# Kernel optimization log

Hardware: AMD Instinct MI355X
Metric: run time of the kernel (lower is better)

Reference implementation:

```python
import math
import jax
import jax.numpy as jnp
from jax import lax
import numpy as np

D_MODEL = 1024
BATCH = 4
SEQ = 4096
DEPTH = 2
DEC_BATCH = 128
DEC_SEQ = 1
PAST_LEN = 8192

GDN_HEADS = 4
GDN_DK = 128
GDN_DV = 128
GDN_CHUNK = 64
CONV_W = 4
LRU_WIDTH = 512
LRU_BLOCKS = 8
LRU_BW = LRU_WIDTH // LRU_BLOCKS
LRU_C = 8.0
SWA_HEADS = 16
SWA_KV_HEADS = 4
SWA_HEAD_DIM = 64
SWA_GROUP = SWA_HEADS // SWA_KV_HEADS
WINDOW = 128
REL_BUCKETS = 32
REL_MAX_DIST = 128
PEER_HEADS = 8
PEER_N_KEYS = 128
PEER_N_EXPERTS = PEER_N_KEYS ** 2
PEER_D_QUERY = 256
PEER_D_SUB = PEER_D_QUERY // 2
PEER_TOPK = 16
PEER_BLOCK = 128
DN_ALPHA = (2 * DEPTH) ** 0.25
DN_BETA = (8 * DEPTH) ** -0.25
LN_EPS = 1e-5
N_AB = (DEPTH + 1) // 2
N_C = DEPTH // 2
GDN_QK_W = GDN_HEADS * GDN_DK
GDN_V_W = GDN_HEADS * GDN_DV
GDN_CONV_CH = 2 * GDN_QK_W + GDN_V_W
AB_IN_COLS = GDN_CONV_CH + GDN_V_W + 2 * GDN_HEADS + 2 * LRU_WIDTH
AB_MIX_W = GDN_V_W + LRU_WIDTH
SWA_Q_W = SWA_HEADS * SWA_HEAD_DIM
SWA_KV_W = SWA_KV_HEADS * SWA_HEAD_DIM
C_IN_COLS = SWA_Q_W + 2 * SWA_KV_W


F32 = jnp.float32


def layer_norm(x, g, b):
    xf = x.astype(F32)
    mu = xf.mean(-1, keepdims=True)
    var = jnp.square(xf - mu).mean(-1, keepdims=True)
    return ((xf - mu) * lax.rsqrt(var + LN_EPS) * g + b).astype(x.dtype)


def causal_conv(x, w, buf, bias=None):
    xp = jnp.concatenate([buf.astype(x.dtype), x], axis=1)
    t_len = x.shape[1]
    y = sum(xp[:, i:i + t_len] * w[i] for i in range(CONV_W))
    if bias is not None:
        y = y + bias
    return y, xp[:, -(CONV_W - 1):]


def l2_normalize(x):
    return x * lax.rsqrt(jnp.sum(x * x, axis=-1, keepdims=True) + 1e-6)


def gated_delta_rule(q, k, v, g, beta, s0):
    bsz, t_len, n_h, _ = q.shape
    n_chunks = -(-t_len // GDN_CHUNK)
    pad = n_chunks * GDN_CHUNK - t_len

    def chunks(t):
        t = jnp.pad(t, [(0, 0), (0, pad)] + [(0, 0)] * (t.ndim - 2))
        t = t.reshape((bsz, n_chunks, GDN_CHUNK) + t.shape[2:])
        return jnp.moveaxis(t, 3, 1)

    q, k, v, g, beta = (chunks(t) for t in (q, k, v, g, beta))
    idx = jnp.arange(GDN_CHUNK)
    incl = idx[:, None] >= idx[None, :]
    strict = idx[:, None] > idx[None, :]
    gc = jnp.cumsum(g, axis=-1)
    decay = jnp.exp(jnp.where(incl, gc[..., :, None] - gc[..., None, :], -jnp.inf))
    kb = k * beta[..., None]
    lower = jnp.where(strict, jnp.einsum('bhncd,bhnsd->bhncs', kb, k) * decay, 0.0)
    rhs = jnp.concatenate([v * beta[..., None], kb * jnp.exp(gc)[..., None]], axis=-1)
    sol = lax.linalg.triangular_solve(lower, rhs, left_side=True, lower=True, unit_diagonal=True)
    u, w = sol[..., :GDN_DV], sol[..., GDN_DV:]
    qk = jnp.einsum('bhncd,bhnsd->bhncs', q, k) * decay

    def step(s, inp):
        q_c, k_c, u_c, w_c, gc_c, qk_c = inp
        v_new = u_c - jnp.einsum('bhcd,bhde->bhce', w_c, s)
        o = (jnp.einsum('bhcd,bhde->bhce', q_c * jnp.exp(gc_c)[..., None], s)
             + jnp.einsum('bhcs,bhse->bhce', qk_c, v_new))
        g_last = gc_c[..., -1:]
        s = (s * jnp.exp(g_last)[..., None]
             + jnp.einsum('bhcd,bhce->bhde', k_c * jnp.exp(g_last - gc_c)[..., None], v_new))
        return s, o

    xs = tuple(jnp.moveaxis(t, 2, 0) for t in (q, k, u, w, gc, qk))
    s_last, o = lax.scan(step, s0, xs)
    o = jnp.moveaxis(o, 0, 2).reshape(bsz, n_h, n_chunks * GDN_CHUNK, GDN_DV)[:, :, :t_len]
    return jnp.moveaxis(o, 1, 2), s_last


def _lru_combine(e1, e2):
    return e1[0] * e2[0], e2[0] * e1[1] + e2[1]


def rg_lru(x, h0, w_r, b_r, w_i, b_i, lam):
    bsz, t_len, _ = x.shape
    xf = x.astype(F32)
    xb = xf.reshape(bsz, t_len, LRU_BLOCKS, LRU_BW)
    r = jax.nn.sigmoid(jnp.einsum('btnc,ncd->btnd', xb, w_r).reshape(bsz, t_len, LRU_WIDTH) + b_r)
    i = jax.nn.sigmoid(jnp.einsum('btnc,ncd->btnd', xb, w_i).reshape(bsz, t_len, LRU_WIDTH) + b_i)
    log_a = -LRU_C * r * jax.nn.softplus(-lam.astype(F32))
    a = jnp.exp(log_a)
    b = jnp.sqrt(-jnp.expm1(2.0 * log_a)) * (i * xf)
    b = b.at[:, 0].add(a[:, 0] * h0.astype(F32))
    _, h = lax.associative_scan(_lru_combine, (a, b), axis=1)
    return h, h[:, -1]


def ab_mixer(x, s0, gdn_buf, h0, lru_buf, w_in, gdn_conv_w, gdn_a_log, gdn_dt_bias, gdn_norm_w,
             lru_conv_w, lru_conv_b, lru_w_r, lru_b_r, lru_w_i, lru_b_i, lru_lam, w_out):
    bsz, t_len, _ = x.shape
    proj = x @ w_in
    splits = np.cumsum([GDN_CONV_CH, GDN_V_W, GDN_HEADS, GDN_HEADS, LRU_WIDTH]).tolist()
    qkv, z, a_raw, b_raw, xr, gate = jnp.split(proj, splits, axis=-1)
    qkv, gdn_buf_new = causal_conv(qkv, gdn_conv_w, gdn_buf)
    qkv = jax.nn.silu(qkv).astype(F32)
    q, k, v = jnp.split(qkv, [GDN_QK_W, 2 * GDN_QK_W], axis=-1)
    q = l2_normalize(q.reshape(bsz, t_len, GDN_HEADS, GDN_DK)) * (GDN_DK ** -0.5)
    k = l2_normalize(k.reshape(bsz, t_len, GDN_HEADS, GDN_DK))
    v = v.reshape(bsz, t_len, GDN_HEADS, GDN_DV)
    beta = jax.nn.sigmoid(b_raw.astype(F32))
    g = -jnp.exp(gdn_a_log.astype(F32)) * jax.nn.softplus(a_raw.astype(F32) + gdn_dt_bias)
    o, s_new = gated_delta_rule(q, k, v, g, beta, s0.astype(F32))
    o = o * lax.rsqrt(jnp.mean(o * o, axis=-1, keepdims=True) + 1e-6) * gdn_norm_w
    o = o * jax.nn.silu(z.astype(F32).reshape(bsz, t_len, GDN_HEADS, GDN_DV))
    o_a = o.reshape(bsz, t_len, GDN_V_W).astype(x.dtype)
    xr, lru_buf_new = causal_conv(xr, lru_conv_w, lru_buf, lru_conv_b)
    h, h_last = rg_lru(xr, h0, lru_w_r, lru_b_r, lru_w_i, lru_b_i, lru_lam)
    o_b = (jax.nn.gelu(gate.astype(F32)) * h).astype(x.dtype)
    y = jnp.concatenate([o_a, o_b], axis=-1) @ w_out
    return y, s_new, gdn_buf_new, h_last, lru_buf_new


def t5_bucket(rel):
    n = jnp.maximum(rel, 0)
    exact = REL_BUCKETS // 2
    nf = jnp.maximum(n, 1).astype(F32)
    large = exact + (jnp.log(nf / exact) / math.log(REL_MAX_DIST / exact)
                     * (REL_BUCKETS - exact)).astype(jnp.int32)
    return jnp.where(n < exact, n, jnp.minimum(large, REL_BUCKETS - 1))


def swa_project(x, w_in, b_in):
    bsz, t_len, _ = x.shape
    proj = x @ w_in + b_in
    q, k, v = jnp.split(proj, [SWA_Q_W, SWA_Q_W + SWA_KV_W], axis=-1)
    return (q.reshape(bsz, t_len, SWA_KV_HEADS, SWA_GROUP, SWA_HEAD_DIM),
            k.reshape(bsz, t_len, SWA_KV_HEADS, SWA_HEAD_DIM),
            v.reshape(bsz, t_len, SWA_KV_HEADS, SWA_HEAD_DIM))


def banded_attention(q, k, v, qpos, kpos, rel_bias, sinks):
    n_blk, n_q = qpos.shape
    n_k = kpos.shape[1]
    rel = qpos[:, :, None] - kpos[:, None, :]
    mask = (rel >= 0) & (rel < WINDOW) & (kpos[:, None, :] >= 0)
    bias = rel_bias.astype(F32)[t5_bucket(rel)]
    bias = bias.reshape(n_blk, n_q, n_k, SWA_KV_HEADS, SWA_GROUP).transpose(0, 3, 4, 1, 2)
    logits = (jnp.einsum('bnqhgd,bnkhd->bnhgqk', q.astype(F32), k.astype(F32)) * (SWA_HEAD_DIM ** -0.5)
              + bias[None])
    logits = jnp.where(mask[None, :, None, None], logits, -jnp.inf)
    sink = sinks.astype(F32).reshape(SWA_KV_HEADS, SWA_GROUP)[None, None, :, :, None, None]
    m = jnp.maximum(logits.max(-1, keepdims=True), sink)
    p = jnp.exp(logits - m)
    probs = p / (p.sum(-1, keepdims=True) + jnp.exp(sink - m))
    return jnp.einsum('bnhgqk,bnkhd->bnqhgd', probs, v.astype(F32))


def swa_prompt(x, w_in, b_in, sinks, w_out, b_out, rel_bias):
    bsz, t_len, _ = x.shape
    q, k, v = swa_project(x, w_in, b_in)
    n_blk = t_len // WINDOW

    def key_blocks(t):
        tp = jnp.concatenate([jnp.zeros_like(t[:, :WINDOW]), t], axis=1)
        prev = tp[:, :t_len].reshape((bsz, n_blk, WINDOW) + t.shape[2:])
        cur = tp[:, WINDOW:].reshape((bsz, n_blk, WINDOW) + t.shape[2:])
        return jnp.concatenate([prev, cur], axis=2)

    base = jnp.arange(n_blk)[:, None] * WINDOW
    qpos = base + jnp.arange(WINDOW)[None, :]
    kpos = base - WINDOW + jnp.arange(2 * WINDOW)[None, :]
    qb = q.reshape(bsz, n_blk, WINDOW, SWA_KV_HEADS, SWA_GROUP, SWA_HEAD_DIM)
    o = banded_attention(qb, key_blocks(k), key_blocks(v), qpos, kpos, rel_bias, sinks)
    y = o.reshape(bsz, t_len, SWA_Q_W).astype(x.dtype) @ w_out + b_out
    return y, k[:, -WINDOW:], v[:, -WINDOW:]


def swa_sample(x, k_buf, v_buf, w_in, b_in, sinks, w_out, b_out, rel_bias):
    bsz, t_len, _ = x.shape
    q, k, v = swa_project(x, w_in, b_in)
    wb = k_buf.shape[1]
    kc = jnp.concatenate([k_buf.astype(k.dtype), k], axis=1)
    vc = jnp.concatenate([v_buf.astype(v.dtype), v], axis=1)
    qpos = (PAST_LEN + jnp.arange(t_len))[None, :]
    kpos = (PAST_LEN - wb + jnp.arange(wb + t_len))[None, :]
    o = banded_attention(q[:, None], kc[:, None], vc[:, None], qpos, kpos, rel_bias, sinks)[:, 0]
    y = o.reshape(bsz, t_len, SWA_Q_W).astype(x.dtype) @ w_out + b_out
    return y, kc[:, -wb:], vc[:, -wb:]


def peer(x, w_q, sub_keys, u_tab, v_tab):
    shp = x.shape
    t = x.reshape(-1, D_MODEL)
    n_tok = t.shape[0]
    n_blocks = -(-n_tok // PEER_BLOCK)
    t = jnp.pad(t, ((0, n_blocks * PEER_BLOCK - n_tok), (0, 0)))
# ... rest of the reference not shown
```

## Files before the change

kernel.hip:

```cpp
#include <hip/hip_runtime.h>
#include <hip/hip_cooperative_groups.h>
#include <cstdio>
#include <cstdint>
namespace cg = cooperative_groups;

namespace pg8 {
#define PG8_LAS __attribute__((address_space(3)))
typedef unsigned short bf16_t;
typedef short bf16x8 __attribute__((ext_vector_type(8)));
typedef float f32x4 __attribute__((ext_vector_type(4)));
typedef unsigned u32x4 __attribute__((ext_vector_type(4)));
constexpr int BM = 256, BK = 64, HALF = 128, HTB = HALF * BK * 2  , STAGE_BYTES = 8 * HTB, NXCD = 8, WGM = 8;

__host__ __device__ __forceinline__ int lds_byte(int r, int c) { const int st = (r >> 4) * 2 + (c >> 5), rr = r & 15, cc = c & 31, ob = rr * 64 + cc * 2; return st * 1024 + (ob ^ (((ob >> 9) & 1) << 5)); }
__host__ __device__ __forceinline__ void stage_rc(int b, int& R, int& C) { const int st = b / 1024, sb = b % 1024, swz = sb ^ (((sb >> 9) & 1) << 5); R = (st >> 1) * 16 + swz / 64; C = (st & 1) * 32 + (swz % 64) / 2; }
__host__ __device__ __forceinline__ int perm32(int rho) { const int n = rho >> 4, i = rho & 15; return 8 * (i >> 2) + 4 * n + (i & 3); }

struct Unit { int pm, pn; };
struct Gemm { const bf16_t* A; const bf16_t* Bt; int M, N, K; };

struct StaticOrder {
    int nM, nN, nwg, G, c;
    __host__ __device__ void init(int M, int N, int G_, int c_) { nM = M / BM; nN = N / BM; nwg = nM * nN; G = G_; c = c_; }
    __host__ __device__ bool next(int i, Unit& u) const {
// ... 383 lines not shown
        vv = nv; g = ng; be = nb;
    }
#pragma unroll
    for (int i = 0; i < 8; ++i) Sout[(((size_t)sq * 4 + h) * 128 + kg * 8 + i) * 128 + dv] = S[i];
}

__device__ __forceinline__ void lru_scan(const float* __restrict__ LA, float* __restrict__ LB, const float* __restrict__ h0,
                                         float* __restrict__ hlast, int tok_base, int T, int nseq, int bx) {
    int tx_ = threadIdx.x; asm volatile("" : "+v"(tx_));
    const int idx = bx * NTH + tx_;
    if (idx >= nseq * 512) return;
    const int sq = idx / 512, c = idx % 512;
    float h = h0 ? h0[(size_t)sq * 512 + c] : 0.f;
    const size_t base = ((size_t)tok_base + (size_t)sq * T) * 512 + c;
#pragma unroll 8
    for (int t = 0; t < T; ++t) {
        const size_t o = base + (size_t)t * 512;
        h = LA[o] * h + LB[o];
        LB[o] = h;
    }
    hlast[(size_t)sq * 512 + c] = h;
}

__device__ __forceinline__ void ab_mix(const bf16* __restrict__ PROJ, const float* __restrict__ O, const float* __restrict__ H, const float* __restrict__ P, const float* __restrict__ CIN,
                                       const float* __restrict__ norm_w, bf16* __restrict__ MIX, int vb) {
    int tx_ = threadIdx.x; asm volatile("" : "+v"(tx_));
    const int tid = tx_ & 255, lane = tid & 63, wid = tid >> 6, t = vb * 2 + (tx_ >> 8);
    const bf16* prow = PROJ + (size_t)t * ABN;
    {
        const int h = wid;
        const float o0 = O[(size_t)t * 512 + h * 128 + lane], o1 = O[(size_t)t * 512 + h * 128 + 64 + lane];
        const float ms = wave_sum(o0 * o0 + o1 * o1) * (1.0f / 128.0f);
        const float sc = rsqrtf(ms + 1e-6f);
        MIX[(size_t)t * 1024 + h * 128 + lane] = (bf16)f2bf(o0 * sc * norm_w[lane] * siluf_(bf2f(prow[C_Z + h * 128 + lane])));
        MIX[(size_t)t * 1024 + h * 128 + 64 + lane] = (bf16)f2bf(o1 * sc * norm_w[64 + lane] * siluf_(bf2f(prow[C_Z + h * 128 + 64 + lane])));
    }
    for (int c = tid; c < 512; c += 256) {
        float hv = H[(size_t)t * 512 + c];
        if (t < NP) hv += P[(size_t)t * 512 + c] * CIN[(size_t)(t >> 6) * 512 + c];
        MIX[(size_t)t * 1024 + 512 + c] = (bf16)f2bf(geluf_(bf2f(prow[C_GATE + c])) * hv);
    }
}

__device__ __forceinline__ void ln_res_w(const float* __restrict__ xrow, const bf16* __restrict__ yrow, const float* __restrict__ g, const float* __restrict__ bta,
                                         float* __restrict__ orow, bf16* __restrict__ obrow, int lane) {
    f32x4 v[4]; float s = 0.f;
#pragma unroll
    for (int j = 0; j < 4; ++j) { const f32x4 x4 = ((const f32x4*)xrow)[lane + 64 * j]; const v2u yb = ((const v2u*)yrow)[lane + 64 * j];
        const f32x4 y4 = (f32x4){bflo(yb.x), bfhi(yb.x), bflo(yb.y), bfhi(yb.y)}; v[j] = x4 * ALPHA + y4; s += (v[j].x + v[j].y) + (v[j].z + v[j].w); }
    const float mean = wave_sum(s) * (1.0f / 1024.0f); float q = 0.f;
#pragma unroll
    for (int j = 0; j < 4; ++j) { v[j] = v[j] - mean; q += (v[j].x * v[j].x + v[j].y * v[j].y) + (v[j].z * v[j].z + v[j].w * v[j].w); }
    const float rs = rsqrtf(wave_sum(q) * (1.0f / 1024.0f) + LN_EPS);
#pragma unroll
    for (int j = 0; j < 4; ++j) {
        const f32x4 g4 = ((const f32x4*)g)[lane + 64 * j], b4 = ((const f32x4*)bta)[lane + 64 * j];
        const f32x4 o = v[j] * rs * g4 + b4;
        ((f32x4*)orow)[lane + 64 * j] = o;
        v2u ob; ob.x = pk2(o.x, o.y); ob.y = pk2(o.z, o.w);
        ((v2u*)obrow)[lane + 64 * j] = ob;
    }
}

__device__ __forceinline__ void peer_topk(const bf16* __restrict__ Q, const float* __restrict__ keys, int* __restrict__ EXP, float* __restrict__ GATE,
                                          int tg, int h, float* smem) {
    const int tid = threadIdx.x, cn = tid & 255, c = cn >> 7, n = cn & 127, th = tid >> 8;
    float (*sq)[256] = (float (*)[256])smem;
    float (*ss)[257] = (float (*)[257])(smem + 32 * 256);
    float (*tvs)[2][16] = (float (*)[2][16])(smem + 32 * 256 + 32 * 257 + 32);
    int (*tis)[2][16] = (int (*)[2][16])(smem + 32 * 256 + 32 * 257 + 32 + 1024);
    for (int i = tid; i < 32 * 256; i += NTH) {
        const int tk = i >> 8, col = i & 255;
        sq[tk][col] = bf2f(Q[(size_t)(tg * 32 + tk) * 2048 + h * 256 + col]);
    }
    __syncthreads();
    float acc[16];
#pragma unroll
    for (int i = 0; i < 16; ++i) acc[i] = 0.f;
    const float* krow = keys + (((size_t)h * 2 + c) * 128 + n) * 128;
    for (int d4 = 0; d4 < 32; ++d4) {
        const float4 kv = *(const float4*)(krow + d4 * 4);
// ... 248 lines not shown
#pragma unroll
    for (int w = 0; w < 8; ++w) var += sred[w];
    const float rs = rsqrtf(var * (1.0f / 1024.0f) + LN_EPS);
    const float o0 = d0 * rs * g[tid * 2] + bta[tid * 2], o1 = d1 * rs * g[tid * 2 + 1] + bta[tid * 2 + 1];
    *(float2*)(orow + tid * 2) = make_float2(o0, o1);
    if (obrow) *(unsigned*)(obrow + tid * 2) = pk2(o0, o1);
    __syncthreads();
}

__device__ __forceinline__ void row_to_fp8_sliced(const float* __restrict__ xrow, unsigned char* __restrict__ tab, int r, float* __restrict__ scale, int lane) {
    f32x4 v[4]; float am = 0.f;
#pragma unroll
    for (int j = 0; j < 4; ++j) { v[j] = *(const f32x4*)(xrow + lane * 16 + j * 4); am = fmaxf(am, fmaxf(fmaxf(fabsf(v[j].x), fabsf(v[j].y)), fmaxf(fabsf(v[j].z), fabsf(v[j].w)))); }
    am = wave_max(am);
    const float s = am > 0.f ? am * (1.0f / 448.0f) : 1.0f, inv = 1.0f / s;
    v4u o; unsigned w;
    w = 0u; w = __builtin_amdgcn_cvt_pk_fp8_f32(v[0].x * inv, v[0].y * inv, w, false); w = __builtin_amdgcn_cvt_pk_fp8_f32(v[0].z * inv, v[0].w * inv, w, true); o.x = w;
    w = 0u; w = __builtin_amdgcn_cvt_pk_fp8_f32(v[1].x * inv, v[1].y * inv, w, false); w = __builtin_amdgcn_cvt_pk_fp8_f32(v[1].z * inv, v[1].w * inv, w, true); o.y = w;
    w = 0u; w = __builtin_amdgcn_cvt_pk_fp8_f32(v[2].x * inv, v[2].y * inv, w, false); w = __builtin_amdgcn_cvt_pk_fp8_f32(v[2].z * inv, v[2].w * inv, w, true); o.z = w;
    w = 0u; w = __builtin_amdgcn_cvt_pk_fp8_f32(v[3].x * inv, v[3].y * inv, w, false); w = __builtin_amdgcn_cvt_pk_fp8_f32(v[3].z * inv, v[3].w * inv, w, true); o.w = w;
    *(v4u*)(tab + ((size_t)(lane >> 3) * 16384 + r) * 128 + (lane & 7) * 16) = o;
    if (lane == 0) *scale = s;
}
__device__ __forceinline__ void peer_u_pass(const float* __restrict__ xrow, const int* __restrict__ exr, const unsigned char* __restrict__ U8x, float* __restrict__ pd, int x, int lane) {
    const int e8 = lane >> 3, c = lane & 7;
    f32x2_t xp[8];
#pragma unroll
    for (int j = 0; j < 4; ++j) { const f32x4 t = *(const f32x4*)(xrow + x * 128 + c * 16 + j * 4); xp[j * 2] = (f32x2_t){t.x, t.y}; xp[j * 2 + 1] = (f32x2_t){t.z, t.w}; }
    const __amdgpu_buffer_rsrc_t ursrc = __builtin_amdgcn_make_buffer_rsrc((void*)U8x, 0, 16384 * 128, 0x00020000);
    v4u wa[8], wb[8];
    float d[16];
    int ids[16];
#pragma unroll
    for (int j = 0; j < 4; ++j) { const v4u t = *(const v4u*)(exr + e8 * 16 + j * 4); ids[j * 4 + 0] = (int)t.x; ids[j * 4 + 1] = (int)t.y; ids[j * 4 + 2] = (int)t.z; ids[j * 4 + 3] = (int)t.w; }
#pragma unroll
    for (int g = 0; g < 8; ++g) wa[g] = __builtin_amdgcn_raw_buffer_load_b128(ursrc, ids[g] * 128 + c * 16, 0, 0);
#pragma unroll
    for (int g = 0; g < 8; ++g) wb[g] = __builtin_amdgcn_raw_buffer_load_b128(ursrc, ids[8 + g] * 128 + c * 16, 0, 0);
#define PU_DOT1(w_, k_) do { a_ = __builtin_elementwise_fma(__builtin_amdgcn_cvt_pk_f32_fp8((w_), false), xp[(k_) * 2], a_); a_ = __builtin_elementwise_fma(__builtin_amdgcn_cvt_pk_f32_fp8((w_), true), xp[(k_) * 2 + 1], a_); } while (0)
#pragma unroll
    for (int g = 0; g < 8; ++g) { f32x2_t a_ = (f32x2_t){0.f, 0.f}; PU_DOT1(wa[g].x, 0); PU_DOT1(wa[g].y, 1); PU_DOT1(wa[g].z, 2); PU_DOT1(wa[g].w, 3); d[g] = a_.x + a_.y; }
#pragma unroll
    for (int g = 0; g < 8; ++g) { f32x2_t a_ = (f32x2_t){0.f, 0.f}; PU_DOT1(wb[g].x, 0); PU_DOT1(wb[g].y, 1); PU_DOT1(wb[g].z, 2); PU_DOT1(wb[g].w, 3); d[8 + g] = a_.x + a_.y; }
#pragma unroll
    for (int g = 0; g < 16; ++g) { d[g] += DPPF(d[g], 0xB1, 0xf); d[g] += DPPF(d[g], 0x4E, 0xf); d[g] += DPPF(d[g], 0x141, 0xf); }
    if (c == 0) {
#pragma unroll
        for (int j = 0; j < 4; ++j) *(f32x4*)(pd + e8 * 16 + j * 4) = (f32x4){d[j * 4 + 0], d[j * 4 + 1], d[j * 4 + 2], d[j * 4 + 3]};
    }
}
#define PV_LOAD(VB, grp) do { _Pragma("unroll") for (int i_ = 0; i_ < 4; ++i_) { const int e_ = (grp) * 4 + i_; \
// ... 111 lines not shown
    for (int g = 0; g < 8; ++g) wb[g] = __builtin_amdgcn_raw_buffer_load_b128(vrsrc, ids[8 + g] * 128 + c * 16, 0, 0);
#pragma unroll
    for (int j = 0; j < 2; ++j) { const f32x4 t = *(const f32x4*)(cfr + e8 * 16 + j * 4), u = *(const f32x4*)(cfr + e8 * 16 + 8 + j * 4);
        cfa[j * 4 + 0] = t.x; cfa[j * 4 + 1] = t.y; cfa[j * 4 + 2] = t.z; cfa[j * 4 + 3] = t.w; cfb[j * 4 + 0] = u.x; cfb[j * 4 + 1] = u.y; cfb[j * 4 + 2] = u.z; cfb[j * 4 + 3] = u.w; }
    f32x2_t ap[8];
#pragma unroll
    for (int i = 0; i < 8; ++i) ap[i] = (f32x2_t){0.f, 0.f};
#define PVS_AXPY(w_, k_) do { ap[(k_) * 2] = __builtin_elementwise_fma(cf2_, __builtin_amdgcn_cvt_pk_f32_fp8((w_), false), ap[(k_) * 2]); ap[(k_) * 2 + 1] = __builtin_elementwise_fma(cf2_, __builtin_amdgcn_cvt_pk_f32_fp8((w_), true), ap[(k_) * 2 + 1]); } while (0)
#pragma unroll
    for (int g = 0; g < 8; ++g) { const f32x2_t cf2_ = (f32x2_t){cfa[g], cfa[g]}; PVS_AXPY(wa[g].x, 0); PVS_AXPY(wa[g].y, 1); PVS_AXPY(wa[g].z, 2); PVS_AXPY(wa[g].w, 3); }
#pragma unroll
    for (int g = 0; g < 8; ++g) { const f32x2_t cf2_ = (f32x2_t){cfb[g], cfb[g]}; PVS_AXPY(wb[g].x, 0); PVS_AXPY(wb[g].y, 1); PVS_AXPY(wb[g].z, 2); PVS_AXPY(wb[g].w, 3); }
#undef PVS_AXPY
    float acc[16];
#pragma unroll
    for (int i = 0; i < 8; ++i) { acc[2 * i] = ap[i].x; acc[2 * i + 1] = ap[i].y; }
#pragma unroll
    for (int i = 0; i < 16; ++i) { float v = acc[i]; v += DPPF(v, 0x128, 0xf); v += __shfl_xor(v, 16); v += __shfl_xor(v, 32); acc[i] = v; }
    if (e8 == 0) {
#pragma unroll
        for (int j = 0; j < 4; ++j) *(f32x4*)(outs + c * 16 + j * 4) = (f32x4){acc[j * 4 + 0], acc[j * 4 + 1], acc[j * 4 + 2], acc[j * 4 + 3]};
    }
}
__device__ __forceinline__ void peer_xc(const float* __restrict__ xrow, const float* __restrict__ srow, const float* __restrict__ g, const float* __restrict__ bta, float* __restrict__ orow, bf16* __restrict__ obrow, int lane) {
    float v[16]; float s = 0.f;
#pragma unroll
    for (int j = 0; j < 4; ++j) { const f32x4 a = *(const f32x4*)(xrow + lane * 16 + j * 4), b = *(const f32x4*)(srow + lane * 16 + j * 4);
        v[j * 4 + 0] = ALPHA * a.x + b.x; v[j * 4 + 1] = ALPHA * a.y + b.y; v[j * 4 + 2] = ALPHA * a.z + b.z; v[j * 4 + 3] = ALPHA * a.w + b.w; }
#pragma unroll
    for (int i = 0; i < 16; ++i) s += v[i];
    const float mean = wave_sum(s) * (1.0f / 1024.0f); float q = 0.f;
#pragma unroll
    for (int i = 0; i < 16; ++i) { v[i] -= mean; q += v[i] * v[i]; }
    const float rs = rsqrtf(wave_sum(q) * (1.0f / 1024.0f) + LN_EPS);
    float o[16];
#pragma unroll
    for (int j = 0; j < 4; ++j) {
        const f32x4 g4 = *(const f32x4*)(g + lane * 16 + j * 4), b4 = *(const f32x4*)(bta + lane * 16 + j * 4);
        o[j * 4 + 0] = v[j * 4 + 0] * rs * g4.x + b4.x; o[j * 4 + 1] = v[j * 4 + 1] * rs * g4.y + b4.y; o[j * 4 + 2] = v[j * 4 + 2] * rs * g4.z + b4.z; o[j * 4 + 3] = v[j * 4 + 3] * rs * g4.w + b4.w;
        *(f32x4*)(orow + lane * 16 + j * 4) = (f32x4){o[j * 4 + 0], o[j * 4 + 1], o[j * 4 + 2], o[j * 4 + 3]};
    }
    if (obrow) {
        v4u w0, w1; w0.x = pk2(o[0], o[1]); w0.y = pk2(o[2], o[3]); w0.z = pk2(o[4], o[5]); w0.w = pk2(o[6], o[7]); w1.x = pk2(o[8], o[9]); w1.y = pk2(o[10], o[11]); w1.z = pk2(o[12], o[13]); w1.w = pk2(o[14], o[15]);
        *(v4u*)(obrow + lane * 16) = w0; *(v4u*)(obrow + lane * 16 + 8) = w1;
    }
}

__device__ __forceinline__ int t5_bucket(int n) {
    if (n < 16) return n;
    const int large = 16 + (int)(logf((float)n / 16.0f) / 2.0794415416798357f * 16.0f);
    return large < 31 ? large : 31;
}
__device__ __forceinline__ void swa_attn(const float* __restrict__ PC, const float* __restrict__ cache_k, const float* __restrict__ cache_v,
                                         const float* __restrict__ rel_bias, const float* __restrict__ sinks, bf16* __restrict__ ATT, int bx) {
    const int tid = threadIdx.x, lane = tid & 63, wid = tid >> 6;
    const int gw = bx * 8 + wid;
    const int t = gw >> 4, h = gw & 15, kvh = h >> 2;
    if (t >= NT) return;
    const bool samp = t >= NP; const int sb = t - NP, pos = t % SEQ;
    const float* qrow = PC + (size_t)t * CN + h * 64;
    float lg[2]; bool valid[2];
#pragma unroll
    for (int rr = 0; rr < 2; ++rr) {
        const int r = lane + 64 * rr;
        const float* krow;
        if (!samp) { valid[rr] = (pos - r) >= 0; krow = PC + (size_t)(valid[rr] ? t - r : t) * CN + 1024 + kvh * 64; }
        else { valid[rr] = true; krow = (r == 0) ? PC + (size_t)t * CN + 1024 + kvh * 64 : cache_k + (((size_t)sb * 128 + (128 - r)) * 4 + kvh) * 64; }
// ... 859 lines not shown
    float* o_p_k = o_p_lru_conv + 6144;
    float* o_p_v = o_p_k + 131072;
    float* o_s_gdn = o_p_v + 131072;
    float* o_s_gdn_conv = o_s_gdn + 8388608;
    float* o_s_lru = o_s_gdn_conv + 589824;
    float* o_s_lru_conv = o_s_lru + 65536;
    float* o_s_k = o_s_lru_conv + 196608;
    float* o_s_v = o_s_k + 4194304;

    unsigned char* ws = ma.ws;
    bf16* WAB_T = (bf16*)(ws + WS_WAB); bf16* WOUT_T = (bf16*)(ws + WS_WOUT); bf16* WQ0_T = (bf16*)(ws + WS_WQ0); bf16* WQ1_T = (bf16*)(ws + WS_WQ1);
    bf16* WINC_T = (bf16*)(ws + WS_WINC); bf16* WOUTC_T = (bf16*)(ws + WS_WOUTC);
    bf16* ABUF = (bf16*)(ws + WS_ABUF);
    bf16* PROJ = (bf16*)(ws + WS_P); float* Y = (float*)(ws + WS_P); bf16* Qb = (bf16*)(ws + WS_P); bf16* PCb = (bf16*)(ws + WS_P); float* Y1 = (float*)(ws + WS_P);
    unsigned char* TAB8 = ws + WS_T; float* TSC = (float*)(ws + WS_T + (size_t)4 * 16384 * D);
    float* R_Q = (float*)(ws + WS_Q + Q_QKVS) - (size_t)NP * 1536; float* X2 = (float*)(ws + WS_A);
    GdnChunkBufs cbuf; cbuf.W = (bf16*)(ws + WS_Q + Q_W); cbuf.QG = (bf16*)(ws + WS_Q + Q_QG); cbuf.KDT = (bf16*)(ws + WS_Q + Q_KDT); cbuf.UT = (bf16*)(ws + WS_Q + Q_UT); cbuf.QK = (bf16*)(ws + WS_Q + Q_QK); cbuf.EGL = (float*)(ws + WS_Q + Q_EGL);
    bf16* Yb = (bf16*)(ws + WS_P);
    float* OUTS = (float*)(ws + WS_Q);
    float* PD = (float*)(ws + WS_P);
    bf16* KEYSB = (bf16*)(ws + WS_KEYS); bf16* WRT = (bf16*)(ws + WS_WGT); bf16* WIT = WRT + 8 * 64 * 64;
    float* HEND = (float*)(ws + WS_HEND); float* PEND = HEND + 4 * 64 * 512; float* CIN = PEND + 4 * 64 * 512;
    float* R_A = (float*)(ws + WS_A); float* R_B = (float*)(ws + WS_B); float* R_O = (float*)(ws + WS_O);
    float* R_X1 = (float*)(ws + WS_X1); float* X3 = R_X1;
    float* R_G = (float*)(ws + WS_G); float* R_BETA = (float*)(ws + WS_BETA); float* R_GATE = (float*)(ws + WS_GATE); int* R_EXP = (int*)(ws + WS_EXP);

    for (int u = tid; u < (LDS_BYTES - RING_BYTES) / 4; u += NTH) ((unsigned*)(lds + RING_BYTES))[u] = 0u;
    __syncthreads();
    XcdBarrier bar = xcd_barrier_post((unsigned*)(ws + WS_CTL), (volatile LAS unsigned*)((LAS unsigned char*)lds + MISC_OFF) + 8);
#define GRID_BAR() do { xcd_barrier(bar); asm volatile("" : "+v"(tid)); lane = tid & 63; } while (0)
#define PHASE_LOOP(n) for (int vb = b0; vb < (n); vb += nb)
#define PHASE_END __syncthreads()
#define GEMM_PHASE_M(Mrows, EPI, Aptr, Btptr, Nn, ...) do { pg8::Gemm g_{(const pg8::bf16_t*)(Aptr), (const pg8::bf16_t*)(Btptr), (Mrows), (Nn), D}; pg8::StaticOrder S_; S_.init((Mrows), (Nn), nb, b0); \
        pg8::EPI E_{__VA_ARGS__}; pg8::gemm_phase<pg8::EPI, pg8::StaticOrder, true, true>((PG8_LAS unsigned char*)lds, g_, S_, E_); } while (0)
#define GEMM_PHASE(EPI, Aptr, Btptr, Nn, ...) GEMM_PHASE_M(MP, EPI, Aptr, Btptr, Nn, __VA_ARGS__)
#define GEMM_PHASE_SPLIT(Aptr, Btptr, Nn, Optr, biasptr) do { GEMM_PHASE_M(NP, EpiStoreBf16, Aptr, Btptr, Nn, Optr, Nn, biasptr, NP, Nn); \
        for (int p_ = b0; p_ < 8 * ((Nn) / 64); p_ += nb) sample_gemm_piece(Aptr, Btptr, biasptr, Optr, Nn, p_, lds); } while (0)

    {
        float* scr = smem + wave * 4096;
        const int gw = b0 * NWAVES + wave, NGW = nb * NWAVES;
        constexpr int I_AB = 16 * 97, I_OUT = 16 * 32, I_Q = 16 * 64, I_INC = 16 * 48;
        constexpr int NITEMS = I_AB + I_OUT + 2 * I_Q + I_INC + I_OUT;
        for (int it = gw; it < NITEMS; it += NGW) {
            int r = it;
            if (r < I_AB) { p0_transpose_item(w_in_ab, D, ABN, WAB_T, scr, r, lane); continue; } r -= I_AB;
            if (r < I_OUT) { p0_transpose_item(w_out_ab, D, D, WOUT_T, scr, r, lane); continue; } r -= I_OUT;
// ... 40 lines not shown
        lru_prep_unit2(PROJ, lru_conv_w, lru_conv_b, WRT, WIT, lru_b_r, lru_b_i, lru_lam, R_B, R_A, HEND, PEND, o_p_lru_conv, (i >> 5) * 64 + 32 + (i & 31), lds); PHASE_END;
        for (int k = 0; k < 2; ++k) gdn_prep_unit(PROJ, gdn_conv_w, gdn_a_log, gdn_dt_bias, cbuf, o_p_gdn_conv, GDN_UN_A(i * 2 + k) + 32 * 4, lds);
    } else if (b0 < 256) {
        const int i = b0 - 192;
        for (int k = 0; k < 4; ++k) gdn_prep_unit(PROJ, gdn_conv_w, gdn_a_log, gdn_dt_bias, cbuf, o_p_gdn_conv, GDN_UN_A(256 + i * 4 + k) + 32 * 4, lds);
    }
    GRID_BAR();
    if (b0 < 64) gdn_seq<32, 64>(cbuf, R_O, o_p_gdn, seq_p >> 2, seq_p & 3, seq_s, lds, seqS, seqcur);
    else if (b0 < 68) lru_carry(HEND, PEND, CIN, o_p_lru, b0 - 64);
    else {
        for (int v = b0 - 68; v < 2048 + 128; v += nb - 68) {
            if (v < 2048) gdn_scan(R_Q, R_G, R_BETA, state_gdn, R_O, o_s_gdn, NP, 1, v & 3, (v >> 2) & 3, v >> 4, smem);
            else lru_scan(R_A, R_B, state_lru, o_s_lru, NP, 1, NS, v - 2048);
            PHASE_END;
        }
        const int gw2 = (b0 - 68) * NWAVES + wave, NGW2 = (nb - 68) * NWAVES;
        for (int m = gw2; m < 512; m += NGW2) row_to_bf16(peer_keys + (size_t)m * D, KEYSB + (size_t)m * D, lane);
        for (int m = gw2; m < 4 * 16384; m += NGW2) {
            const int k = m >> 14, r = m & 16383;
            row_to_fp8_sliced(((k & 1) ? peer_v : peer_u) + ((size_t)(k >> 1) * 16384 + r) * D, TAB8 + (size_t)k * 16384 * D, r, TSC + m, lane);
        }
    }
    GRID_BAR();
    PHASE_LOOP(NT / 2) { ab_mix(PROJ, R_O, R_B, R_A, CIN, gdn_norm_w, ABUF, vb); }
    GRID_BAR();
    GEMM_PHASE_SPLIT(ABUF, WOUT_T, D, Yb, (const float*)nullptr);
    GRID_BAR();
    PHASE_LOOP(NT / 8) { const int t = vb * 8 + wave;
        ln_res_w(t < NP ? x_prompt + (size_t)t * D : x_sample + (size_t)(t - NP) * D, Yb + (size_t)t * D, ln_mix_g, ln_mix_b, R_X1 + (size_t)t * D, ABUF + (size_t)t * D, lane); }
    GRID_BAR();
    GEMM_PHASE_SPLIT(ABUF, WQ0_T, 2048, Qb, (const float*)nullptr);
    GRID_BAR();
    if ((nb & 7) == 0) { peer_topk_stage_keys(KEYSB, b0 & 7, lds); PHASE_LOOP((NT / 64) * 8) { peer_topk4(Qb, R_EXP, R_GATE, vb >> 3, vb & 7, lds); } }
    else PHASE_LOOP((NT / 64) * 8) { peer_topk_stage_keys(KEYSB, vb & 7, lds); peer_topk4(Qb, R_EXP, R_GATE, vb >> 3, vb & 7, lds); }
    GRID_BAR();
    asm volatile("" : "+v"(tid)); lane = tid & 63;
    for (int tg = b0 >> 3; tg < NT / 8; tg += nb >> 3) { const int t = tg * 8 + wave, x = b0 & 7;
        peer_u_pass(R_X1 + (size_t)t * D, R_EXP + (size_t)t * 128, TAB8 + (size_t)x * 16384 * 128, PD + ((size_t)x * NT + t) * 128, x, lane); }
    GRID_BAR();
    PHASE_LOOP(NT / 8) { const int t = vb * 8 + wave; peer_xk(R_EXP + (size_t)t * 128, R_GATE + (size_t)t * 128, PD + (size_t)t * 128, TSC, TSC + 16384, lane); }
    GRID_BAR();
    for (int tg = b0 >> 3; tg < NT / 8; tg += nb >> 3) { const int t = tg * 8 + wave, x = b0 & 7;
        peer_v_slice(R_EXP + (size_t)t * 128, R_GATE + (size_t)t * 128, TAB8 + (size_t)16384 * D + (size_t)x * 16384 * 128, OUTS + (size_t)t * D + x * 128, lane); }
    GRID_BAR();
    PHASE_LOOP(NT / 8) { const int t = vb * 8 + wave; peer_xc(R_X1 + (size_t)t * D, OUTS + (size_t)t * D, ln_ffn_g, ln_ffn_b, X2 + (size_t)t * D, ABUF + (size_t)t * D, lane); }
    GRID_BAR();

    GEMM_PHASE(EpiStoreBf16, ABUF, WINC_T, CN, PCb, CN, b_in_c, NT, CN);
    GRID_BAR();
    PHASE_LOOP(1024 + 256 + (NB * 128 + NS * 128) / 2) {
        if (vb < 1024) attn_unit(PCb, rel_bias, swa_sinks, ABUF, vb, lds);
        else if (vb < 1280) swa_attn_sample(PCb, cache_k, cache_v, rel_bias, swa_sinks, ABUF, (vb - 1024) * 8 + wave, lane);
        else swa_kv_out2(PCb, cache_k, cache_v, o_p_k, o_p_v, o_s_k, o_s_v, vb - 1280);
    }
    GRID_BAR();
    GEMM_PHASE_SPLIT(ABUF, WOUTC_T, D, Yb, b_out_c);
    GRID_BAR();
    PHASE_LOOP(NT / 8) { const int t = vb * 8 + wave;
        ln_res_w(X2 + (size_t)t * D, Yb + (size_t)t * D, ln_mix_g + D, ln_mix_b + D, X3 + (size_t)t * D, ABUF + (size_t)t * D, lane); }
    GRID_BAR();
    GEMM_PHASE_SPLIT(ABUF, WQ1_T, 2048, Qb, (const float*)nullptr);
    GRID_BAR();
    if ((nb & 7) == 0) { peer_topk_stage_keys(KEYSB + (size_t)8 * 2 * 128 * 128, b0 & 7, lds); PHASE_LOOP((NT / 64) * 8) { peer_topk4(Qb, R_EXP, R_GATE, vb >> 3, vb & 7, lds); } }
    else PHASE_LOOP((NT / 64) * 8) { peer_topk_stage_keys(KEYSB + (size_t)8 * 2 * 128 * 128, vb & 7, lds); peer_topk4(Qb, R_EXP, R_GATE, vb >> 3, vb & 7, lds); }
    GRID_BAR();
    asm volatile("" : "+v"(tid)); lane = tid & 63;
    for (int tg = b0 >> 3; tg < NT / 8; tg += nb >> 3) { const int t = tg * 8 + wave, x = b0 & 7;
        peer_u_pass(X3 + (size_t)t * D, R_EXP + (size_t)t * 128, TAB8 + (size_t)2 * 16384 * D + (size_t)x * 16384 * 128, PD + ((size_t)x * NT + t) * 128, x, lane); }
    GRID_BAR();
    PHASE_LOOP(NT / 8) { const int t = vb * 8 + wave; peer_xk(R_EXP + (size_t)t * 128, R_GATE + (size_t)t * 128, PD + (size_t)t * 128, TSC + 2 * 16384, TSC + 3 * 16384, lane); }
    GRID_BAR();
    for (int tg = b0 >> 3; tg < NT / 8; tg += nb >> 3) { const int t = tg * 8 + wave, x = b0 & 7;
        peer_v_slice(R_EXP + (size_t)t * 128, R_GATE + (size_t)t * 128, TAB8 + (size_t)3 * 16384 * D + (size_t)x * 16384 * 128, OUTS + (size_t)t * D + x * 128, lane); }
    GRID_BAR();
    PHASE_LOOP(NT / 8) { const int t = vb * 8 + wave; peer_xc(X3 + (size_t)t * D, OUTS + (size_t)t * D, ln_ffn_g + D, ln_ffn_b + D, o_y + (size_t)t * D, nullptr, lane); }
}
}

extern "C" void kernel_launch(void* const* d_in, const int* in_sizes, int n_in,
                              void* d_out, int out_size, void* d_ws, size_t ws_size,
                              hipStream_t stream) {
    static int grid_blocks = 0;
    if (!grid_blocks) {
        int dev = 0, cus = 0, per_cu = 0;
        (void)hipGetDevice(&dev);
        (void)hipDeviceGetAttribute(&cus, hipDeviceAttributeMultiprocessorCount, dev);
        if (hipFuncSetAttribute((const void*)fwd_megakernel, hipFuncAttributeMaxDynamicSharedMemorySize, LDS_BYTES) != hipSuccess) { fprintf(stderr, "hipFuncSetAttribute failed\n"); grid_blocks = -1; return; }
        (void)hipOccupancyMaxActiveBlocksPerMultiprocessor(&per_cu, (const void*)fwd_megakernel, NTH, LDS_BYTES);
        if (per_cu < 1) { fprintf(stderr, "occupancy query says %d blocks per CU\n", per_cu); grid_blocks = -1; return; }
        if (cus * per_cu < 256) { fprintf(stderr, "this kernel needs 256 co-resident workgroups (device reports %d CUs x %d)\n", cus, per_cu); grid_blocks = -1; return; }
        grid_blocks = 256;
    }
    if (grid_blocks < 0) return;
    (void)hipMemsetAsync((char*)d_ws + WS_CTL, 0, CTL_ZERO_BYTES, stream);
    MegaArgs ma{};
    for (int i = 0; i < 35; ++i) ma.in[i] = (const float*)d_in[i];
    ma.out = (float*)d_out;
    ma.ws = (unsigned char*)d_ws;
// ... 5 lines not shown
```

Measured before the change: 2.073 ms.

## Keep residual stream in bf16 buffers and vectorize ab_mix per-wave

Drops the fp32 residual copies (R_X1/X2/X3). Later phases now read the bf16 ABUF / XRES copies instead, which cuts global write and read traffic across several grid-barrier phases. ab_mix is rewritten so one wave handles one token with 8-wide vector loads and DPP reductions, replacing the earlier half-block-per-token scalar version. The cost is that the residual, the PEER input and the LayerNorm input are now rounded to bf16, which changes numerics slightly.

```diff
diff --git a/kernel.hip b/kernel.hip
--- a/kernel.hip
+++ b/kernel.hip
@@ -429,31 +429,53 @@
     hlast[(size_t)sq * 512 + c] = h;
 }
 
-__device__ __forceinline__ void ab_mix(const bf16* __restrict__ PROJ, const float* __restrict__ O, const float* __restrict__ H, const float* __restrict__ P, const float* __restrict__ CIN,
-                                       const float* __restrict__ norm_w, bf16* __restrict__ MIX, int vb) {
-    int tx_ = threadIdx.x; asm volatile("" : "+v"(tx_));
-    const int tid = tx_ & 255, lane = tid & 63, wid = tid >> 6, t = vb * 2 + (tx_ >> 8);
+__device__ __forceinline__ void ab_mix_w(const bf16* __restrict__ PROJ, const float* __restrict__ O, const float* __restrict__ H, const float* __restrict__ P, const float* __restrict__ CIN,
+                                         const float* __restrict__ norm_w, bf16* __restrict__ MIX, int t, int lane) {
     const bf16* prow = PROJ + (size_t)t * ABN;
     {
-        const int h = wid;
-        const float o0 = O[(size_t)t * 512 + h * 128 + lane], o1 = O[(size_t)t * 512 + h * 128 + 64 + lane];
-        const float ms = wave_sum(o0 * o0 + o1 * o1) * (1.0f / 128.0f);
-        const float sc = rsqrtf(ms + 1e-6f);
-        MIX[(size_t)t * 1024 + h * 128 + lane] = (bf16)f2bf(o0 * sc * norm_w[lane] * siluf_(bf2f(prow[C_Z + h * 128 + lane])));
-        MIX[(size_t)t * 1024 + h * 128 + 64 + lane] = (bf16)f2bf(o1 * sc * norm_w[64 + lane] * siluf_(bf2f(prow[C_Z + h * 128 + 64 + lane])));
-    }
-    for (int c = tid; c < 512; c += 256) {
-        float hv = H[(size_t)t * 512 + c];
-        if (t < NP) hv += P[(size_t)t * 512 + c] * CIN[(size_t)(t >> 6) * 512 + c];
-        MIX[(size_t)t * 1024 + 512 + c] = (bf16)f2bf(geluf_(bf2f(prow[C_GATE + c])) * hv);
-    }
-}
-
-__device__ __forceinline__ void ln_res_w(const float* __restrict__ xrow, const bf16* __restrict__ yrow, const float* __restrict__ g, const float* __restrict__ bta,
-                                         float* __restrict__ orow, bf16* __restrict__ obrow, int lane) {
+        const int c0 = lane * 8;
+        const f32x4 o0 = *(const f32x4*)(O + (size_t)t * 512 + c0), o1 = *(const f32x4*)(O + (size_t)t * 512 + c0 + 4);
+        const v4u zb = *(const v4u*)(prow + C_Z + c0);
+        const f32x4 w0 = *(const f32x4*)(norm_w + (c0 & 127)), w1 = *(const f32x4*)(norm_w + (c0 & 127) + 4);
+        float ss = (o0.x * o0.x + o0.y * o0.y) + (o0.z * o0.z + o0.w * o0.w) + (o1.x * o1.x + o1.y * o1.y) + (o1.z * o1.z + o1.w * o1.w);
+        ss += DPPF(ss, 0xB1, 0xf); ss += DPPF(ss, 0x4E, 0xf); ss += DPPF(ss, 0x141, 0xf); ss += DPPF(ss, 0x140, 0xf);
+        const float sc = rsqrtf(ss * (1.0f / 128.0f) + 1e-6f);
+        const float z[8] = {bflo(zb.x), bfhi(zb.x), bflo(zb.y), bfhi(zb.y), bflo(zb.z), bfhi(zb.z), bflo(zb.w), bfhi(zb.w)};
+        const float ov[8] = {o0.x, o0.y, o0.z, o0.w, o1.x, o1.y, o1.z, o1.w}, wv[8] = {w0.x, w0.y, w0.z, w0.w, w1.x, w1.y, w1.z, w1.w};
+        float r[8];
+#pragma unroll
+        for (int i = 0; i < 8; ++i) r[i] = ov[i] * sc * wv[i] * (z[i] * __frcp_rn(1.0f + __expf(-z[i])));
+        v4u ob; ob.x = pk2(r[0], r[1]); ob.y = pk2(r[2], r[3]); ob.z = pk2(r[4], r[5]); ob.w = pk2(r[6], r[7]);
+        *(v4u*)(MIX + (size_t)t * 1024 + c0) = ob;
+    }
+    {
+        const int c0 = lane * 8;
+        const v4u gb = *(const v4u*)(prow + C_GATE + c0);
+        f32x4 h0 = *(const f32x4*)(H + (size_t)t * 512 + c0), h1 = *(const f32x4*)(H + (size_t)t * 512 + c0 + 4);
+        if (t < NP) {
+            const f32x4 p0 = *(const f32x4*)(P + (size_t)t * 512 + c0), p1 = *(const f32x4*)(P + (size_t)t * 512 + c0 + 4);
+            const f32x4 ci0 = *(const f32x4*)(CIN + (size_t)(t >> 6) * 512 + c0), ci1 = *(const f32x4*)(CIN + (size_t)(t >> 6) * 512 + c0 + 4);
+            h0 = h0 + p0 * ci0; h1 = h1 + p1 * ci1;
+        }
+        const float gv[8] = {bflo(gb.x), bfhi(gb.x), bflo(gb.y), bfhi(gb.y), bflo(gb.z), bfhi(gb.z), bflo(gb.w), bfhi(gb.w)}, hv[8] = {h0.x, h0.y, h0.z, h0.w, h1.x, h1.y, h1.z, h1.w};
+        float r[8];
+#pragma unroll
+        for (int i = 0; i < 8; ++i) r[i] = geluf_(gv[i]) * hv[i];
+        v4u ob; ob.x = pk2(r[0], r[1]); ob.y = pk2(r[2], r[3]); ob.z = pk2(r[4], r[5]); ob.w = pk2(r[6], r[7]);
+        *(v4u*)(MIX + (size_t)t * 1024 + 512 + c0) = ob;
+    }
+}
+
+template <bool XBF>
+__device__ __forceinline__ void ln_res_w(const void* __restrict__ xrow_, const bf16* __restrict__ yrow, const float* __restrict__ g, const float* __restrict__ bta,
+                                         bf16* __restrict__ obrow, int lane) {
     f32x4 v[4]; float s = 0.f;
 #pragma unroll
-    for (int j = 0; j < 4; ++j) { const f32x4 x4 = ((const f32x4*)xrow)[lane + 64 * j]; const v2u yb = ((const v2u*)yrow)[lane + 64 * j];
+    for (int j = 0; j < 4; ++j) {
+        f32x4 x4;
+        if (XBF) { const v2u xb = ((const v2u*)xrow_)[lane + 64 * j]; x4 = (f32x4){bflo(xb.x), bfhi(xb.x), bflo(xb.y), bfhi(xb.y)}; }
+        else x4 = ((const f32x4*)xrow_)[lane + 64 * j];
+        const v2u yb = ((const v2u*)yrow)[lane + 64 * j];
         const f32x4 y4 = (f32x4){bflo(yb.x), bfhi(yb.x), bflo(yb.y), bfhi(yb.y)}; v[j] = x4 * ALPHA + y4; s += (v[j].x + v[j].y) + (v[j].z + v[j].w); }
     const float mean = wave_sum(s) * (1.0f / 1024.0f); float q = 0.f;
 #pragma unroll
@@ -463,7 +485,6 @@
     for (int j = 0; j < 4; ++j) {
         const f32x4 g4 = ((const f32x4*)g)[lane + 64 * j], b4 = ((const f32x4*)bta)[lane + 64 * j];
         const f32x4 o = v[j] * rs * g4 + b4;
-        ((f32x4*)orow)[lane + 64 * j] = o;
         v2u ob; ob.x = pk2(o.x, o.y); ob.y = pk2(o.z, o.w);
         ((v2u*)obrow)[lane + 64 * j] = ob;
     }
@@ -758,11 +779,12 @@
     *(v4u*)(tab + ((size_t)(lane >> 3) * 16384 + r) * 128 + (lane & 7) * 16) = o;
     if (lane == 0) *scale = s;
 }
-__device__ __forceinline__ void peer_u_pass(const float* __restrict__ xrow, const int* __restrict__ exr, const unsigned char* __restrict__ U8x, float* __restrict__ pd, int x, int lane) {
+__device__ __forceinline__ void peer_u_pass(const bf16* __restrict__ xrow, const int* __restrict__ exr, const unsigned char* __restrict__ U8x, float* __restrict__ pd, int x, int lane) {
     const int e8 = lane >> 3, c = lane & 7;
     f32x2_t xp[8];
 #pragma unroll
-    for (int j = 0; j < 4; ++j) { const f32x4 t = *(const f32x4*)(xrow + x * 128 + c * 16 + j * 4); xp[j * 2] = (f32x2_t){t.x, t.y}; xp[j * 2 + 1] = (f32x2_t){t.z, t.w}; }
+    for (int j = 0; j < 2; ++j) { const v4u t = *(const v4u*)(xrow + x * 128 + c * 16 + j * 8);
+        xp[j * 4 + 0] = (f32x2_t){bflo(t.x), bfhi(t.x)}; xp[j * 4 + 1] = (f32x2_t){bflo(t.y), bfhi(t.y)}; xp[j * 4 + 2] = (f32x2_t){bflo(t.z), bfhi(t.z)}; xp[j * 4 + 3] = (f32x2_t){bflo(t.w), bfhi(t.w)}; }
     const __amdgpu_buffer_rsrc_t ursrc = __builtin_amdgcn_make_buffer_rsrc((void*)U8x, 0, 16384 * 128, 0x00020000);
     v4u wa[8], wb[8];
     float d[16];
@@ -920,11 +942,11 @@
         for (int j = 0; j < 4; ++j) *(f32x4*)(outs + c * 16 + j * 4) = (f32x4){acc[j * 4 + 0], acc[j * 4 + 1], acc[j * 4 + 2], acc[j * 4 + 3]};
     }
 }
-__device__ __forceinline__ void peer_xc(const float* __restrict__ xrow, const float* __restrict__ srow, const float* __restrict__ g, const float* __restrict__ bta, float* __restrict__ orow, bf16* __restrict__ obrow, int lane) {
+__device__ __forceinline__ void peer_xc(const bf16* __restrict__ xrow, const float* __restrict__ srow, const float* __restrict__ g, const float* __restrict__ bta, float* __restrict__ orow, bf16* __restrict__ obrow, bf16* __restrict__ obrow2, int lane) {
     float v[16]; float s = 0.f;
 #pragma unroll
-    for (int j = 0; j < 4; ++j) { const f32x4 a = *(const f32x4*)(xrow + lane * 16 + j * 4), b = *(const f32x4*)(srow + lane * 16 + j * 4);
-        v[j * 4 + 0] = ALPHA * a.x + b.x; v[j * 4 + 1] = ALPHA * a.y + b.y; v[j * 4 + 2] = ALPHA * a.z + b.z; v[j * 4 + 3] = ALPHA * a.w + b.w; }
+    for (int j = 0; j < 4; ++j) { const v2u ab = *(const v2u*)(xrow + lane * 16 + j * 4); const f32x4 b = *(const f32x4*)(srow + lane * 16 + j * 4);
+        v[j * 4 + 0] = ALPHA * bflo(ab.x) + b.x; v[j * 4 + 1] = ALPHA * bfhi(ab.x) + b.y; v[j * 4 + 2] = ALPHA * bflo(ab.y) + b.z; v[j * 4 + 3] = ALPHA * bfhi(ab.y) + b.w; }
 #pragma unroll
     for (int i = 0; i < 16; ++i) s += v[i];
     const float mean = wave_sum(s) * (1.0f / 1024.0f); float q = 0.f;
@@ -936,11 +958,12 @@
     for (int j = 0; j < 4; ++j) {
         const f32x4 g4 = *(const f32x4*)(g + lane * 16 + j * 4), b4 = *(const f32x4*)(bta + lane * 16 + j * 4);
         o[j * 4 + 0] = v[j * 4 + 0] * rs * g4.x + b4.x; o[j * 4 + 1] = v[j * 4 + 1] * rs * g4.y + b4.y; o[j * 4 + 2] = v[j * 4 + 2] * rs * g4.z + b4.z; o[j * 4 + 3] = v[j * 4 + 3] * rs * g4.w + b4.w;
-        *(f32x4*)(orow + lane * 16 + j * 4) = (f32x4){o[j * 4 + 0], o[j * 4 + 1], o[j * 4 + 2], o[j * 4 + 3]};
+        if (orow) *(f32x4*)(orow + lane * 16 + j * 4) = (f32x4){o[j * 4 + 0], o[j * 4 + 1], o[j * 4 + 2], o[j * 4 + 3]};
     }
     if (obrow) {
         v4u w0, w1; w0.x = pk2(o[0], o[1]); w0.y = pk2(o[2], o[3]); w0.z = pk2(o[4], o[5]); w0.w = pk2(o[6], o[7]); w1.x = pk2(o[8], o[9]); w1.y = pk2(o[10], o[11]); w1.z = pk2(o[12], o[13]); w1.w = pk2(o[14], o[15]);
         *(v4u*)(obrow + lane * 16) = w0; *(v4u*)(obrow + lane * 16 + 8) = w1;
+        if (obrow2) { *(v4u*)(obrow2 + lane * 16) = w0; *(v4u*)(obrow2 + lane * 16 + 8) = w1; }
     }
 }
 
@@ -1846,7 +1869,7 @@
     bf16* KEYSB = (bf16*)(ws + WS_KEYS); bf16* WRT = (bf16*)(ws + WS_WGT); bf16* WIT = WRT + 8 * 64 * 64;
     float* HEND = (float*)(ws + WS_HEND); float* PEND = HEND + 4 * 64 * 512; float* CIN = PEND + 4 * 64 * 512;
     float* R_A = (float*)(ws + WS_A); float* R_B = (float*)(ws + WS_B); float* R_O = (float*)(ws + WS_O);
-    float* R_X1 = (float*)(ws + WS_X1); float* X3 = R_X1;
+    bf16* XRES = (bf16*)(ws + WS_X1);
     float* R_G = (float*)(ws + WS_G); float* R_BETA = (float*)(ws + WS_BETA); float* R_GATE = (float*)(ws + WS_GATE); int* R_EXP = (int*)(ws + WS_EXP);
 
     for (int u = tid; u < (LDS_BYTES - RING_BYTES) / 4; u += NTH) ((unsigned*)(lds + RING_BYTES))[u] = 0u;
@@ -1933,12 +1956,12 @@
         }
     }
     GRID_BAR();
-    PHASE_LOOP(NT / 2) { ab_mix(PROJ, R_O, R_B, R_A, CIN, gdn_norm_w, ABUF, vb); }
+    PHASE_LOOP(NT / 8) { ab_mix_w(PROJ, R_O, R_B, R_A, CIN, gdn_norm_w, ABUF, vb * 8 + wave, lane); }
     GRID_BAR();
     GEMM_PHASE_SPLIT(ABUF, WOUT_T, D, Yb, (const float*)nullptr);
     GRID_BAR();
     PHASE_LOOP(NT / 8) { const int t = vb * 8 + wave;
-        ln_res_w(t < NP ? x_prompt + (size_t)t * D : x_sample + (size_t)(t - NP) * D, Yb + (size_t)t * D, ln_mix_g, ln_mix_b, R_X1 + (size_t)t * D, ABUF + (size_t)t * D, lane); }
+        ln_res_w<false>(t < NP ? x_prompt + (size_t)t * D : x_sample + (size_t)(t - NP) * D, Yb + (size_t)t * D, ln_mix_g, ln_mix_b, ABUF + (size_t)t * D, lane); }
     GRID_BAR();
     GEMM_PHASE_SPLIT(ABUF, WQ0_T, 2048, Qb, (const float*)nullptr);
     GRID_BAR();
@@ -1947,14 +1970,14 @@
     GRID_BAR();
     asm volatile("" : "+v"(tid)); lane = tid & 63;
     for (int tg = b0 >> 3; tg < NT / 8; tg += nb >> 3) { const int t = tg * 8 + wave, x = b0 & 7;
-        peer_u_pass(R_X1 + (size_t)t * D, R_EXP + (size_t)t * 128, TAB8 + (size_t)x * 16384 * 128, PD + ((size_t)x * NT + t) * 128, x, lane); }
+        peer_u_pass(ABUF + (size_t)t * D, R_EXP + (size_t)t * 128, TAB8 + (size_t)x * 16384 * 128, PD + ((size_t)x * NT + t) * 128, x, lane); }
     GRID_BAR();
     PHASE_LOOP(NT / 8) { const int t = vb * 8 + wave; peer_xk(R_EXP + (size_t)t * 128, R_GATE + (size_t)t * 128, PD + (size_t)t * 128, TSC, TSC + 16384, lane); }
     GRID_BAR();
     for (int tg = b0 >> 3; tg < NT / 8; tg += nb >> 3) { const int t = tg * 8 + wave, x = b0 & 7;
         peer_v_slice(R_EXP + (size_t)t * 128, R_GATE + (size_t)t * 128, TAB8 + (size_t)16384 * D + (size_t)x * 16384 * 128, OUTS + (size_t)t * D + x * 128, lane); }
     GRID_BAR();
-    PHASE_LOOP(NT / 8) { const int t = vb * 8 + wave; peer_xc(R_X1 + (size_t)t * D, OUTS + (size_t)t * D, ln_ffn_g, ln_ffn_b, X2 + (size_t)t * D, ABUF + (size_t)t * D, lane); }
+    PHASE_LOOP(NT / 8) { const int t = vb * 8 + wave; peer_xc(ABUF + (size_t)t * D, OUTS + (size_t)t * D, ln_ffn_g, ln_ffn_b, nullptr, ABUF + (size_t)t * D, XRES + (size_t)t * D, lane); }
     GRID_BAR();
 
     GEMM_PHASE(EpiStoreBf16, ABUF, WINC_T, CN, PCb, CN, b_in_c, NT, CN);
@@ -1968,7 +1991,7 @@
     GEMM_PHASE_SPLIT(ABUF, WOUTC_T, D, Yb, b_out_c);
     GRID_BAR();
     PHASE_LOOP(NT / 8) { const int t = vb * 8 + wave;
-        ln_res_w(X2 + (size_t)t * D, Yb + (size_t)t * D, ln_mix_g + D, ln_mix_b + D, X3 + (size_t)t * D, ABUF + (size_t)t * D, lane); }
+        ln_res_w<true>(XRES + (size_t)t * D, Yb + (size_t)t * D, ln_mix_g + D, ln_mix_b + D, ABUF + (size_t)t * D, lane); }
     GRID_BAR();
     GEMM_PHASE_SPLIT(ABUF, WQ1_T, 2048, Qb, (const float*)nullptr);
     GRID_BAR();
@@ -1977,14 +2000,14 @@
     GRID_BAR();
     asm volatile("" : "+v"(tid)); lane = tid & 63;
     for (int tg = b0 >> 3; tg < NT / 8; tg += nb >> 3) { const int t = tg * 8 + wave, x = b0 & 7;
-        peer_u_pass(X3 + (size_t)t * D, R_EXP + (size_t)t * 128, TAB8 + (size_t)2 * 16384 * D + (size_t)x * 16384 * 128, PD + ((size_t)x * NT + t) * 128, x, lane); }
+        peer_u_pass(ABUF + (size_t)t * D, R_EXP + (size_t)t * 128, TAB8 + (size_t)2 * 16384 * D + (size_t)x * 16384 * 128, PD + ((size_t)x * NT + t) * 128, x, lane); }
     GRID_BAR();
     PHASE_LOOP(NT / 8) { const int t = vb * 8 + wave; peer_xk(R_EXP + (size_t)t * 128, R_GATE + (size_t)t * 128, PD + (size_t)t * 128, TSC + 2 * 16384, TSC + 3 * 16384, lane); }
     GRID_BAR();
     for (int tg = b0 >> 3; tg < NT / 8; tg += nb >> 3) { const int t = tg * 8 + wave, x = b0 & 7;
         peer_v_slice(R_EXP + (size_t)t * 128, R_GATE + (size_t)t * 128, TAB8 + (size_t)3 * 16384 * D + (size_t)x * 16384 * 128, OUTS + (size_t)t * D + x * 128, lane); }
     GRID_BAR();
-    PHASE_LOOP(NT / 8) { const int t = vb * 8 + wave; peer_xc(X3 + (size_t)t * D, OUTS + (size_t)t * D, ln_ffn_g + D, ln_ffn_b + D, o_y + (size_t)t * D, nullptr, lane); }
+    PHASE_LOOP(NT / 8) { const int t = vb * 8 + wave; peer_xc(ABUF + (size_t)t * D, OUTS + (size_t)t * D, ln_ffn_g + D, ln_ffn_b + D, o_y + (size_t)t * D, nullptr, nullptr, lane); }
 }
 }
 
```

Result: faster. 1.960 ms (-5.5%).
